# Kernel tuning notes

Measured on AMD Instinct MI355X. Metric: run time of the kernel, lower is better.

Reference implementation:

```python
import jax, jax.numpy as jnp
from jax import lax
import numpy as np

D_MODEL = 1024
BATCH = 2
SEQ = 8192
DEPTH = 4

POOL_WINDOWS = (2, 4, 8, 16)
POOL_GROUPS = 4
POOL_W = D_MODEL // 2
POOL_GC = POOL_W // POOL_GROUPS
HEAD_DIM = 64
B_HEADS = 8
B_W = B_HEADS * HEAD_DIM
IDX_HEADS = 8
IDX_DIM = 32
DSA_TOPK = 256
C_HEADS = 8
C_KV_GROUPS = 2
C_W = C_HEADS * HEAD_DIM
KVW = C_KV_GROUPS * HEAD_DIM
CMP_LEN = 32
CMP_STRIDE = 16
SLC_LEN = 64
SLC_N = 16
WIN = 512
FORCE_BONUS = 1e4
N_BRANCH = 3
QBLK = 128
LN_EPS = 1e-5
NEG = -1e30
ALPHA = (2 * DEPTH) ** 0.25
BETA = (8 * DEPTH) ** -0.25

IN_WIDTHS = (POOL_W, POOL_W,
             B_W, HEAD_DIM, HEAD_DIM, B_W,
             IDX_HEADS * IDX_DIM, IDX_DIM, IDX_HEADS,
             C_W, KVW, KVW, KVW, KVW, KVW, KVW,
             C_HEADS * 3, C_W,
             N_BRANCH * D_MODEL)
N_IN = sum(IN_WIDTHS)


def _layernorm(x, g, b):
    xf = x.astype(jnp.float32)
    mu = jnp.mean(xf, axis=-1, keepdims=True)
    var = jnp.mean(jnp.square(xf - mu), axis=-1, keepdims=True)
    return ((xf - mu) * lax.rsqrt(var + LN_EPS) * g + b).astype(x.dtype)


def _masked_softmax(s, mask):
    p = jax.nn.softmax(jnp.where(mask, s.astype(jnp.float32), NEG), axis=-1)
    return p * mask


def _pool_mixer(xa, w, b, scale):
    B_, S, _ = xa.shape
    xg = xa.reshape(B_, S, POOL_GROUPS, POOL_GC)
    c = jnp.pad(jnp.cumsum(xg.astype(jnp.float32), axis=1), ((0, 0), (1, 0), (0, 0), (0, 0)))
    pos = jnp.arange(1, S + 1, dtype=jnp.float32)
    outs = []
    for g, wnd in enumerate(POOL_WINDOWS):
        cg = c[:, :, g]
        lo = jnp.pad(cg[:, :S + 1 - wnd], ((0, 0), (wnd - 1, 0), (0, 0)))
        mean = (cg[:, 1:] - lo) / jnp.minimum(pos, float(wnd))[None, :, None]
        outs.append(mean - xg[:, :, g].astype(jnp.float32))
    pooled = jnp.stack(outs, axis=2).astype(xa.dtype)
    y = jnp.einsum('bsgc,gcd->bsgd', pooled, w) + b
    return y.reshape(B_, S, POOL_W) * scale


def _dsa_mixer(q, k, v, iq, ik, iw):
    B_, S = q.shape[:2]
    topk = min(DSA_TOPK, S // 4)
    nb = S // QBLK
    key_pos = jnp.arange(S)
    gather = jax.vmap(lambda kk, ii: kk[ii])

    def block(i):
        q0 = i * QBLK
        t = q0 + jnp.arange(QBLK)
        qb = lax.dynamic_slice_in_dim(q, q0, QBLK, axis=1)
        iqb = lax.dynamic_slice_in_dim(iq, q0, QBLK, axis=1)
        iwb = lax.dynamic_slice_in_dim(iw, q0, QBLK, axis=1)
        rel = jax.nn.relu(jnp.einsum('bthd,bsd->bths', iqb, ik))
        score = jnp.einsum('bths,bth->bts', rel, iwb).astype(jnp.float32)
        causal = key_pos[None, :] <= t[:, None]
        score = jnp.where(causal[None], score, NEG)
        _, idx = lax.top_k(score, topk)
        kg = gather(k, idx)
        vg = gather(v, idx)
        s = jnp.einsum('bthd,btkd->bthk', qb, kg) * (HEAD_DIM ** -0.5)
        valid = (idx <= t[None, :, None])[:, :, None, :]
        p = _masked_softmax(s, valid).astype(v.dtype)
        return jnp.einsum('bthk,btkd->bthd', p, vg)

    o = lax.map(block, jnp.arange(nb))
    return o.transpose(1, 0, 2, 3, 4).reshape(B_, S, B_W)


def _nsa_mixer(q, kc_tok, vc_tok, ks, vs, kw, vw, gates, pos_k, pos_v, w1k, w2k, w1v, w2v):
    B_, S = q.shape[:2]
    G, R, dh = C_KV_GROUPS, C_HEADS // C_KV_GROUPS, HEAD_DIM
    nb = S // QBLK
    n_c = (S - CMP_LEN) // CMP_STRIDE + 1
    n_s = S // SLC_LEN
    n_sel = min(SLC_N, n_s)
    nk_sel = n_sel * SLC_LEN
    c_start = jnp.arange(n_c) * CMP_STRIDE
    blk_idx = c_start[:, None] + jnp.arange(CMP_LEN)[None, :]

    def compress(tok, pos, w1, w2):
        blk = tok[:, blk_idx] + pos[:, None, :]
        blk = blk.transpose(0, 1, 3, 2, 4).reshape(B_, n_c, G, CMP_LEN * dh)
        h = jax.nn.silu(jnp.einsum('bngf,fe->bnge', blk, w1))
        return jnp.einsum('bnge,ef->bngf', h, w2)

    kcmp = compress(kc_tok, pos_k, w1k, w2k)
    vcmp = compress(vc_tok, pos_v, w1v, w2v)
    cmp_end = c_start + CMP_LEN - 1
    s_start = jnp.arange(n_s) * SLC_LEN
    overlap = ((c_start[:, None] <= s_start[None, :] + SLC_LEN - 1)
               & (cmp_end[:, None] >= s_start[None, :])).astype(jnp.float32)
    ksT = ks.transpose(0, 2, 1, 3)
    vsT = vs.transpose(0, 2, 1, 3)
    kw_pad = jnp.pad(kw, ((0, 0), (WIN, 0), (0, 0), (0, 0)))
    vw_pad = jnp.pad(vw, ((0, 0), (WIN, 0), (0, 0), (0, 0)))
    gather2 = jax.vmap(jax.vmap(lambda kk, ii: kk[ii]))
    sel_j = jnp.arange(n_s)
    scale = HEAD_DIM ** -0.5

    def block(i):
        q0 = i * QBLK
        t = q0 + jnp.arange(QBLK)
        qb = lax.dynamic_slice_in_dim(q, q0, QBLK, axis=1).reshape(B_, QBLK, G, R, dh) * scale
        s_c = jnp.einsum('btgrd,bngd->btgrn', qb, kcmp)
        m_c = (cmp_end[None, :] <= t[:, None])[None, :, None, None, :]
        p_c = _masked_softmax(s_c, m_c)
        o_c = jnp.einsum('btgrn,bngd->btgrd', p_c.astype(vcmp.dtype), vcmp)
        imp = jnp.einsum('btgrn,ns->btgs', p_c, overlap)
        blk_t = t // SLC_LEN
        forced = (sel_j[None, :] == 0) | (sel_j[None, :] == blk_t[:, None]) | (sel_j[None, :] == blk_t[:, None] - 1)
        admissible = s_start[None, :] <= t[:, None]
        imp = imp + jnp.where(forced, FORCE_BONUS, 0.0)[None, :, None, :]
        imp = jnp.where(admissible[None, :, None, :], imp, NEG)
        _, sel = lax.top_k(imp, n_sel)
        tok = (sel[..., None] * SLC_LEN + jnp.arange(SLC_LEN)).reshape(B_, QBLK, G, nk_sel)
        tokT = tok.transpose(0, 2, 1, 3).reshape(B_, G, QBLK * nk_sel)
        kg = gather2(ksT, tokT).reshape(B_, G, QBLK, nk_sel, dh)
        vg = gather2(vsT, tokT).reshape(B_, G, QBLK, nk_sel, dh)
        s_s = jnp.einsum('btgrd,bgtkd->btgrk', qb, kg)
        m_s = (tok <= t[None, :, None, None])[:, :, :, None, :]
        p_s = _masked_softmax(s_s, m_s).astype(vg.dtype)
        o_s = jnp.einsum('btgrk,bgtkd->btgrd', p_s, vg)
        kwb = lax.dynamic_slice_in_dim(kw_pad, q0, QBLK + WIN, axis=1)
        vwb = lax.dynamic_slice_in_dim(vw_pad, q0, QBLK + WIN, axis=1)
        kpos = q0 - WIN + jnp.arange(QBLK + WIN)
        m_w = (kpos[None, :] >= 0) & (kpos[None, :] <= t[:, None]) & (kpos[None, :] > t[:, None] - WIN)
        s_w = jnp.einsum('btgrd,bkgd->btgrk', qb, kwb)
        p_w = _masked_softmax(s_w, m_w[None, :, None, None, :]).astype(vwb.dtype)
        o_w = jnp.einsum('btgrk,bkgd->btgrd', p_w, vwb)
        gb = jax.nn.sigmoid(lax.dynamic_slice_in_dim(gates, q0, QBLK, axis=1)).reshape(B_, QBLK, G, R, 3)
        o = gb[..., 0:1] * o_c + gb[..., 1:2] * o_s + gb[..., 2:3] * o_w
        return o.reshape(B_, QBLK, C_W)

    o = lax.map(block, jnp.arange(nb))
    return o.transpose(1, 0, 2, 3).reshape(B_, S, C_W)


def _layer(x, w_in, b_in, pool_w, pool_b, pool_scale, pos_k, pos_v, w1k, w2k, w1v, w2v,
           w_pa, w_pb, w_pc, w_o, ln_g, ln_b):
    B_, S, _ = x.shape
    u = jnp.einsum('bsd,de->bse', x, w_in) + b_in
    points = [int(p) for p in np.cumsum(IN_WIDTHS)[:-1]]
    (a_x, a_z, b_q, b_k, b_v, b_z, i_q, i_k, i_w, c_q, c_kc, c_vc, c_ks, c_vs,
     c_kw, c_vw, c_g, c_z, g_merge) = jnp.split(u, points, axis=-1)
    y_a = _pool_mixer(a_x, pool_w, pool_b, pool_scale) * jax.nn.silu(a_z)
    y_b = _dsa_mixer(b_q.reshape(B_, S, B_HEADS, HEAD_DIM), b_k, b_v,
                     i_q.reshape(B_, S, IDX_HEADS, IDX_DIM), i_k,
                     i_w * (IDX_HEADS ** -0.5 * IDX_DIM ** -0.5)) * jax.nn.silu(b_z)
    kv = lambda t_: t_.reshape(B_, S, C_KV_GROUPS, HEAD_DIM)
    y_c = _nsa_mixer(c_q.reshape(B_, S, C_HEADS, HEAD_DIM), kv(c_kc), kv(c_vc), kv(c_ks), kv(c_vs),
                     kv(c_kw), kv(c_vw), c_g.reshape(B_, S, C_HEADS, 3),
                     pos_k, pos_v, w1k, w2k, w1v, w2v) * jax.nn.silu(c_z)
    g = jax.nn.sigmoid(g_merge).reshape(B_, S, N_BRANCH, D_MODEL)
    m = (g[:, :, 0] * jnp.einsum('bse,ed->bsd', y_a, w_pa)
         + g[:, :, 1] * jnp.einsum('bse,ed->bsd', y_b, w_pb)
         + g[:, :, 2] * jnp.einsum('bse,ed->bsd', y_c, w_pc))
    out = jnp.einsum('bsd,de->bse', m, w_o)
    return _layernorm(ALPHA * x + out, ln_g, ln_b)


def setup_inputs(seed: int = 0) -> dict:
    key = jax.random.key(seed)
    ks = jax.random.split(key, 19)
    nrm = lambda k, shape, s: jax.random.normal(k, shape, jnp.float32) * s
    L, D = DEPTH, D_MODEL
    return {
        "x": nrm(ks[0], (BATCH, SEQ, D), 1.0),
        "w_in": nrm(ks[1], (L, D, N_IN), D ** -0.5),
        "b_in": nrm(ks[2], (L, N_IN), 0.02),
        "pool_w": nrm(ks[3], (L, POOL_GROUPS, POOL_GC, POOL_GC), POOL_GC ** -0.5),
        "pool_b": nrm(ks[4], (L, POOL_GROUPS, POOL_GC), 0.02),
        "pool_scale": 1.0 + nrm(ks[5], (L, POOL_W), 0.02),
        "cmp_pos_k": nrm(ks[6], (L, CMP_LEN, HEAD_DIM), 0.1),
        "cmp_pos_v": nrm(ks[7], (L, CMP_LEN, HEAD_DIM), 0.1),
        "cmp_w1_k": nrm(ks[8], (L, CMP_LEN * HEAD_DIM, HEAD_DIM), (CMP_LEN * HEAD_DIM) ** -0.5),
        "cmp_w2_k": nrm(ks[9], (L, HEAD_DIM, HEAD_DIM), HEAD_DIM ** -0.5),
        "cmp_w1_v": nrm(ks[10], (L, CMP_LEN * HEAD_DIM, HEAD_DIM), (CMP_LEN * HEAD_DIM) ** -0.5),
        "cmp_w2_v": nrm(ks[11], (L, HEAD_DIM, HEAD_DIM), HEAD_DIM ** -0.5),
        "w_proj_a": nrm(ks[12], (L, POOL_W, D), POOL_W ** -0.5 * BETA),
        "w_proj_b": nrm(ks[13], (L, B_W, D), B_W ** -0.5 * BETA),
        "w_proj_c": nrm(ks[14], (L, C_W, D), C_W ** -0.5 * BETA),
        "w_o": nrm(ks[15], (L, D, D), D ** -0.5 * BETA),
        "ln_g": 1.0 + nrm(ks[16], (L, D), 0.02),
        "ln_b": nrm(ks[17], (L, D), 0.02),
    }


def reference(x, w_in, b_in, pool_w, pool_b, pool_scale, cmp_pos_k, cmp_pos_v, cmp_w1_k, cmp_w2_k,
              cmp_w1_v, cmp_w2_v, w_proj_a, w_proj_b, w_proj_c, w_o, ln_g, ln_b):
    h = x
    for l in range(DEPTH):
        h = _layer(h, w_in[l], b_in[l], pool_w[l], pool_b[l], pool_scale[l],
                   cmp_pos_k[l], cmp_pos_v[l], cmp_w1_k[l], cmp_w2_k[l], cmp_w1_v[l], cmp_w2_v[l],
                   w_proj_a[l], w_proj_b[l], w_proj_c[l], w_o[l], ln_g[l], ln_b[l])
    return h
```

## Files before the change

kernel.hip:

```cpp
#include <hip/hip_runtime.h>
#include <hip/hip_cooperative_groups.h>
#include <cstdio>
#include <cstdint>
namespace cg = cooperative_groups;

typedef _Float16 half_t;
typedef _Float16 h8 __attribute__((ext_vector_type(8)));
typedef _Float16 h4 __attribute__((ext_vector_type(4)));
typedef float f32x4 __attribute__((ext_vector_type(4)));
typedef float f32x16 __attribute__((ext_vector_type(16)));

#define SEQ 8192
#define DM 1024
#define NTOK 16384
#define DEPTH 4
#define NIN 7360
#define NU 7424
#define ALPHA_F 1.681792830507429f
#define NEGF (-1e30f)

#define C_AX 0
#define C_AZ 512
#define C_BQ 1024
#define C_BZ 1536
// ... 104 lines not shown
  if (n < 7328) return 2432 + (n - 7296);
  if (n < 7336) return 2464 + (n - 7328);
  if (n < 7360) return 3752 + (n - 7336);
  return -1;
}

__device__ __forceinline__ float wave_sum(float v) {
#pragma unroll
  for (int o = 32; o > 0; o >>= 1) v += __shfl_xor(v, o);
  return v;
}
__device__ __forceinline__ float sigmoidf_(float x) { return 1.f / (1.f + __expf(-x)); }
__device__ __forceinline__ float siluf_(float x) { return x / (1.f + __expf(-x)); }

template <int NI, class LA, class LB, class EP>
__device__ __forceinline__ void gemm_tile(int K, LA loadA, LB loadB, EP epi, char* smem) {
  constexpr int BN = NI * 64;
  constexpr int NB = BN / 32;
  half_t* sA = (half_t*)smem;
  half_t* sB = sA + 128 * 72;
  int tid = threadIdx.x;
  asm volatile("" : "+v"(tid));
  const int lane = tid & 63, wid = tid >> 6;
  const int wm = wid >> 1, wn = wid & 1;
  f32x16 acc[2][NI];
#pragma unroll
  for (int i = 0; i < 2; ++i)
#pragma unroll
    for (int j = 0; j < NI; ++j)
#pragma unroll
      for (int r = 0; r < 16; ++r) acc[i][j][r] = 0.f;
  const int lr = tid >> 3, lc = (tid & 7) * 8;
  uint4 ra[4], rb[NB];
#pragma unroll
  for (int i = 0; i < 4; ++i) ra[i] = loadA(lr + 32 * i, lc);
#pragma unroll
  for (int i = 0; i < NB; ++i) rb[i] = loadB(lr + 32 * i, lc);
  const int nk = K >> 6;
  for (int kt = 0; kt < nk; ++kt) {
    __syncthreads();
#pragma unroll
    for (int i = 0; i < 4; ++i) *(uint4*)&sA[(lr + 32 * i) * 72 + lc] = ra[i];
#pragma unroll
    for (int i = 0; i < NB; ++i) *(uint4*)&sB[(lr + 32 * i) * 72 + lc] = rb[i];
    __syncthreads();
    if (kt + 1 < nk) {
      const int kk = (kt + 1) * 64 + lc;
#pragma unroll
      for (int i = 0; i < 4; ++i) ra[i] = loadA(lr + 32 * i, kk);
#pragma unroll
      for (int i = 0; i < NB; ++i) rb[i] = loadB(lr + 32 * i, kk);
    }
#pragma unroll
    for (int s = 0; s < 4; ++s) {
      h8 af[2], bf[NI];
#pragma unroll
      for (int mi = 0; mi < 2; ++mi)
        af[mi] = *(const h8*)&sA[(wm * 64 + mi * 32 + (lane & 31)) * 72 + s * 16 + (lane >> 5) * 8];
#pragma unroll
      for (int ni = 0; ni < NI; ++ni)
        bf[ni] = *(const h8*)&sB[(wn * (NI * 32) + ni * 32 + (lane & 31)) * 72 + s * 16 + (lane >> 5) * 8];
#pragma unroll
      for (int mi = 0; mi < 2; ++mi)
#pragma unroll
        for (int ni = 0; ni < NI; ++ni)
          acc[mi][ni] = __builtin_amdgcn_mfma_f32_32x32x16_f16(af[mi], bf[ni], acc[mi][ni], 0, 0, 0);
    }
  }
#pragma unroll
  for (int mi = 0; mi < 2; ++mi)
#pragma unroll
    for (int ni = 0; ni < NI; ++ni)
#pragma unroll
      for (int r = 0; r < 16; ++r) {
        const int row = wm * 64 + mi * 32 + (r & 3) + 8 * (r >> 2) + 4 * (lane >> 5);
        const int col = wn * (NI * 32) + ni * 32 + (lane & 31);
        epi(mi, ni, r, row, col, acc[mi][ni][r]);
      }
}

template <class LA, class LB, class EP>
__device__ __forceinline__ void gemm_tile_big(int K, LA loadA, LB loadB, EP epi, char* smem) {
  half_t* sA = (half_t*)smem;
  half_t* sB = sA + 256 * 72;
  int tid = threadIdx.x;
  asm volatile("" : "+v"(tid));
  const int lane = tid & 63, wid = tid >> 6;
  const int wm = wid >> 1, wn = wid & 1;
  f32x16 acc[4][2];
#pragma unroll
  for (int i = 0; i < 4; ++i)
#pragma unroll
    for (int j = 0; j < 2; ++j)
#pragma unroll
      for (int r = 0; r < 16; ++r) acc[i][j][r] = 0.f;
  const int lr = tid >> 3, lc = (tid & 7) * 8;
  uint4 ra[8], rb[4];
#pragma unroll
  for (int i = 0; i < 8; ++i) ra[i] = loadA(lr + 32 * i, lc);
#pragma unroll
  for (int i = 0; i < 4; ++i) rb[i] = loadB(lr + 32 * i, lc);
  const int nk = K >> 6;
  for (int kt = 0; kt < nk; ++kt) {
    __syncthreads();
#pragma unroll
    for (int i = 0; i < 8; ++i) *(uint4*)&sA[(lr + 32 * i) * 72 + lc] = ra[i];
#pragma unroll
    for (int i = 0; i < 4; ++i) *(uint4*)&sB[(lr + 32 * i) * 72 + lc] = rb[i];
    __syncthreads();
    if (kt + 1 < nk) {
      const int kk = (kt + 1) * 64 + lc;
#pragma unroll
      for (int i = 0; i < 8; ++i) ra[i] = loadA(lr + 32 * i, kk);
#pragma unroll
      for (int i = 0; i < 4; ++i) rb[i] = loadB(lr + 32 * i, kk);
    }
#pragma unroll
    for (int s = 0; s < 4; ++s) {
      h8 af[4], bf[2];
#pragma unroll
      for (int mi = 0; mi < 4; ++mi)
        af[mi] = *(const h8*)&sA[(wm * 128 + mi * 32 + (lane & 31)) * 72 + s * 16 + (lane >> 5) * 8];
#pragma unroll
      for (int ni = 0; ni < 2; ++ni)
        bf[ni] = *(const h8*)&sB[(wn * 64 + ni * 32 + (lane & 31)) * 72 + s * 16 + (lane >> 5) * 8];
#pragma unroll
      for (int mi = 0; mi < 4; ++mi)
#pragma unroll
        for (int ni = 0; ni < 2; ++ni)
          acc[mi][ni] = __builtin_amdgcn_mfma_f32_32x32x16_f16(af[mi], bf[ni], acc[mi][ni], 0, 0, 0);
    }
  }
#pragma unroll
  for (int mi = 0; mi < 4; ++mi)
#pragma unroll
    for (int ni = 0; ni < 2; ++ni)
#pragma unroll
      for (int r = 0; r < 16; ++r) {
        const int row = wm * 128 + mi * 32 + (r & 3) + 8 * (r >> 2) + 4 * (lane >> 5);
        const int col = wn * 64 + ni * 32 + (lane & 31);
        epi(mi, ni, r, row, col, acc[mi][ni][r]);
      }
}

template <class CM>
__device__ __forceinline__ void tconv_tile(const float* __restrict__ src, int lds_, half_t* __restrict__ dst, int ldd,
                                           int n0, int k0, CM cmap, char* smem) {
  float* t = (float*)smem;
  int tid = threadIdx.x;
  asm volatile("" : "+v"(tid));
  {
    const int n = tid & 63;
    const int c = cmap(n0 + n);
#pragma unroll 4
    for (int i = 0; i < 16; ++i) {
      const int k = (tid >> 6) + 4 * i;
      t[k * 65 + n] = (c >= 0) ? src[(size_t)(k0 + k) * lds_ + c] : 0.f;
    }
  }
  __syncthreads();
#pragma unroll
  for (int i = 0; i < 2; ++i) {
    const int idx = tid + 256 * i;
    const int n = idx >> 3, kc = (idx & 7) * 8;
    h8 v;
#pragma unroll
    for (int j = 0; j < 8; ++j) v[j] = (half_t)t[(kc + j) * 65 + n];
    *(h8*)&dst[(size_t)(n0 + n) * ldd + k0 + kc] = v;
  }
  __syncthreads();
}

__device__ __forceinline__ void ln_rows(const KP& p, int lprev, bool final_) {
  int tid = threadIdx.x;
  asm volatile("" : "+v"(tid));
  const int lane = tid & 63, wid = tid >> 6;
  const int gw = blockIdx.x * 4 + wid, nw = gridDim.x * 4;
  for (int row = gw; row < NTOK; row += nw) {
    const float4* rp = (const float4*)((lprev < 0 ? p.x() : (const float*)p.u()) + (size_t)row * DM);
    float4 v[4];
    float s = 0.f;
#pragma unroll
    for (int i = 0; i < 4; ++i) {
      v[i] = rp[lane + 64 * i];
      s += v[i].x + v[i].y + v[i].z + v[i].w;
    }
    if (lprev >= 0) {
      float mu = wave_sum(s) * (1.f / DM);
      float q = 0.f;
#pragma unroll
      for (int i = 0; i < 4; ++i) {
        float a = v[i].x - mu, b = v[i].y - mu, c = v[i].z - mu, d = v[i].w - mu;
        q += a * a + b * b + c * c + d * d;
      }
      float rstd = rsqrtf(wave_sum(q) * (1.f / DM) + 1e-5f);
      const float4* g4 = (const float4*)(p.ln_g() + lprev * DM);
      const float4* b4 = (const float4*)(p.ln_b() + lprev * DM);
#pragma unroll
      for (int i = 0; i < 4; ++i) {
        float4 g = g4[lane + 64 * i], bb = b4[lane + 64 * i];
        v[i].x = (v[i].x - mu) * rstd * g.x + bb.x;
        v[i].y = (v[i].y - mu) * rstd * g.y + bb.y;
        v[i].z = (v[i].z - mu) * rstd * g.z + bb.z;
        v[i].w = (v[i].w - mu) * rstd * g.w + bb.w;
      }
    }
    if (final_) {
      float4* op = (float4*)(p.out() + (size_t)row * DM);
#pragma unroll
      for (int i = 0; i < 4; ++i) op[lane + 64 * i] = v[i];
    } else {
      float4* op = (float4*)(p.xr() + (size_t)row * DM);
      h4* hp = (h4*)(p.xh() + (size_t)row * DM);
#pragma unroll
      for (int i = 0; i < 4; ++i) {
        op[lane + 64 * i] = v[i];
        h4 hv;
        hv[0] = (half_t)v[i].x; hv[1] = (half_t)v[i].y; hv[2] = (half_t)v[i].z; hv[3] = (half_t)v[i].w;
        hp[lane + 64 * i] = hv;
      }
    }
  }
}

__device__ __forceinline__ void prep_weights(const KP& p, int l, char* smem) {
  int tid = threadIdx.x;
  asm volatile("" : "+v"(tid));
  const int total = 1856 + 384 + 256 + 16 + 64 + 2;
  for (int it = blockIdx.x; it < total; it += gridDim.x) {
    if (it < 1856) {
      const int nt = it >> 4, kt = it & 15;
      tconv_tile(p.w_in() + (size_t)l * DM * NIN, NIN, p.winT(), DM, nt * 64, kt * 64,
                 [](int n) { return orig_col(n); }, smem);
    } else if (it < 1856 + 384) {
      const int j = it - 1856;
      const int w = j >> 7, r = j & 127, nt = r >> 3, kt = r & 7;
      const float* src = (w == 0 ? p.wpa() : (w == 1 ? p.wpb() : p.wpc())) + (size_t)l * 512 * DM;
      tconv_tile(src, DM, p.wpT() + (size_t)w * DM * 512, 512, nt * 64, kt * 64, [](int n) { return n; }, smem);
    } else if (it < 1856 + 384 + 256) {
      const int j = it - 1856 - 384;
      const int nt = j >> 4, kt = j & 15;
      tconv_tile(p.wo() + (size_t)l * DM * DM, DM, p.woT(), DM, nt * 64, kt * 64, [](int n) { return n; }, smem);
    } else if (it < 1856 + 384 + 256 + 16) {
      const int j = it - 1856 - 384 - 256;
      const int g = j >> 2, nt = (j >> 1) & 1, kt = j & 1;
      tconv_tile(p.pool_w() + ((size_t)l * 4 + g) * 128 * 128, 128, p.poolT() + (size_t)g * 128 * 128, 128, nt * 64,
                 kt * 64, [](int n) { return n; }, smem);
    } else if (it < 1856 + 384 + 256 + 16 + 64) {
      const int j = it - 1856 - 384 - 256 - 16;
      const int kv = j >> 5, kt = j & 31;
      const float* src = (kv ? p.w1v() : p.w1k()) + (size_t)l * 2048 * 64;
      tconv_tile(src, 64, p.w1T() + (size_t)kv * 64 * 2048, 2048, 0, kt * 64, [](int n) { return n; }, smem);
    } else {
      const int kv = it - (1856 + 384 + 256 + 16 + 64);
      const float* w1 = (kv ? p.w1v() : p.w1k()) + (size_t)l * 2048 * 64;
      const float* pos = (kv ? p.pos_v() : p.pos_k()) + (size_t)l * 2048;
      float* red = (float*)smem;
      const int e = tid & 63, part = tid >> 6;
      float sa = 0.f, sb = 0.f, sc_ = 0.f, sd = 0.f;
      const float* wq = w1 + (size_t)part * 512 * 64 + e;
      const float* pq = pos + part * 512;
#pragma unroll 4
      for (int f = 0; f < 512; f += 4) {
        sa += pq[f] * wq[(size_t)f * 64];
        sb += pq[f + 1] * wq[(size_t)(f + 1) * 64];
        sc_ += pq[f + 2] * wq[(size_t)(f + 2) * 64];
        sd += pq[f + 3] * wq[(size_t)(f + 3) * 64];
      }
      const float s = (sa + sb) + (sc_ + sd);
      red[tid] = s;
      __syncthreads();
      if (tid < 64) p.posb()[kv * 64 + tid] = red[tid] + red[tid + 64] + red[tid + 128] + red[tid + 192];
      __syncthreads();
    }
  }
}

template <class F>
__device__ __forceinline__ void xcd_schedule(int* q, int xcc, int ngroups, int gsize, char* smem, F f) {
  int* s_item = (int*)(smem + SMEM_BYTES - 16);
#pragma unroll 1
  for (int dy = 0; dy < 8; ++dy) {
    const int y = (xcc + dy) & 7;
    for (;;) {
      if (threadIdx.x == 0) *s_item = atomicAdd(&q[y], 1);
      __syncthreads();
      const int i = *s_item;
      __syncthreads();
      const int grp = (i / gsize) * 8 + y;
      if (grp >= ngroups) break;
      f(grp, i % gsize);
    }
  }
}

__device__ __forceinline__ void phase_inproj(const KP& p, int l, char* smem, int* q, int xcc) {
  const float* bias = p.b_in() + (size_t)l * NIN;
  xcd_schedule(q, xcc, 128, 32, smem, [&](int grp, int within) __attribute__((always_inline)) {
    const int mt = (grp & 15) * 4 + (within & 3), nt = (grp >> 4) * 8 + (within >> 2);
    if (nt >= 58) return;
    const int m0 = mt * 256, n0 = nt * 128;
    const half_t* A = p.xh() + (size_t)m0 * DM;
    const half_t* B = p.winT() + (size_t)n0 * DM;
    int tidx = threadIdx.x;
    asm volatile("" : "+v"(tidx));
    const int lane = tidx & 63, wn = (tidx >> 6) & 1;
    float bv[2];
#pragma unroll
    for (int ni = 0; ni < 2; ++ni) {
      const int oc = orig_col(n0 + wn * 64 + ni * 32 + (lane & 31));
      bv[ni] = oc >= 0 ? bias[oc] : 0.f;
    }
    half_t* vT = (nt == 53) ? p.vsT() : ((nt == 55) ? p.vwT() : nullptr);
    gemm_tile_big(
        DM, [&](int r, int k) { return *(const uint4*)(A + (size_t)r * DM + k); },
        [&](int r, int k) { return *(const uint4*)(B + (size_t)r * DM + k); },
        [&](int mi, int ni, int r, int row, int col, float v) {
          const half_t hv = (half_t)(v + bv[ni]);
          const int tok = m0 + row;
          p.u()[(size_t)tok * NU + n0 + col] = hv;
          if (vT) {
            const int b = tok >> 13, t = tok & 8191;
            vT[((size_t)(b * 2 + (col >> 6)) * 64 + (col & 63)) * SEQ + t] = hv;
          }
        },
        smem);
  });
}

__device__ __forceinline__ void pool_item(const KP& p, int l, int item, char* smem) {
  const int g = item & 3, mt = item >> 2;
  const int m0 = mt * 128;
  const int wnd = 2 << g;
  const half_t* B = p.poolT() + (size_t)g * 128 * 128;
  int tidx = threadIdx.x;
  asm volatile("" : "+v"(tidx));
  const int lane = tidx & 63, wn = (tidx >> 6) & 1;
  float pb[2], ps[2];
#pragma unroll
  for (int ni = 0; ni < 2; ++ni) {
    const int d = wn * 64 + ni * 32 + (lane & 31);
    pb[ni] = p.pool_b()[(size_t)l * 512 + g * 128 + d];
    ps[ni] = p.pool_scale()[(size_t)l * 512 + g * 128 + d];
  }
  gemm_tile<2>(
      128,
      [&](int r, int k) {
        const int tok = m0 + r, t = tok & 8191;
        const int cnt = min(t + 1, wnd);
        const half_t* base = p.u() + (size_t)tok * NU + C_AX + g * 128 + k;
        float s[8];
#pragma unroll
        for (int j = 0; j < 8; ++j) s[j] = 0.f;
        h8 cur = *(const h8*)base;
        for (int q = 0; q < cnt; ++q) {
          h8 v = *(const h8*)(base - (size_t)q * NU);
#pragma unroll
          for (int j = 0; j < 8; ++j) s[j] += (float)v[j];
        }
        const float inv = 1.f / (float)cnt;
        h8 o;
#pragma unroll
        for (int j = 0; j < 8; ++j) o[j] = (half_t)(s[j] * inv - (float)cur[j]);
        return *(uint4*)&o;
      },
      [&](int r, int k) { return *(const uint4*)(B + (size_t)r * 128 + k); },
      [&](int mi, int ni, int r, int row, int col, float v) {
        const int tok = m0 + row;
        const float z = (float)p.u()[(size_t)tok * NU + C_AZ + g * 128 + col];
        p.ya()[(size_t)tok * 512 + g * 128 + col] = (half_t)((v + pb[ni]) * ps[ni] * siluf_(z));
      },
      smem);
}

__device__ __forceinline__ void compress_item(const KP& p, int l, int item, char* smem) {
  const int mt = item & 3, kv = (item >> 2) & 1, g = (item >> 3) & 1, b = item >> 4;
  int tid = threadIdx.x;
  asm volatile("" : "+v"(tid));
  const int ccol = (kv ? C_CVC : C_CKC) + g * 64;
  const half_t* ub = p.u() + (size_t)b * SEQ * NU + ccol;
  const half_t* B = p.w1T() + (size_t)kv * 64 * 2048;
  float* hid = (float*)(smem + 28672);
  const float* posb = p.posb() + kv * 64;
  gemm_tile<1>(
      2048,
      [&](int r, int k) {
        const int n = mt * 128 + r;
        if (n >= 511) return make_uint4(0, 0, 0, 0);
        const int tok = 16 * n + (k >> 6);
        return *(const uint4*)(ub + (size_t)tok * NU + (k & 63));
      },
      [&](int r, int k) { return *(const uint4*)(B + (size_t)r * 2048 + k); },
      [&](int mi, int ni, int r, int row, int col, float v) { hid[row * 65 + col] = siluf_(v + posb[col]); }, smem);
  __syncthreads();
  float* w2s = (float*)smem;
  const float* w2 = (kv ? p.w2v() : p.w2k()) + (size_t)l * 4096;
  for (int i = tid; i < 4096; i += 256) w2s[i] = w2[i];
  __syncthreads();
  {
    const int n = tid >> 1, fh = (tid & 1) * 32;
    float acc[32];
#pragma unroll
    for (int f = 0; f < 32; ++f) acc[f] = 0.f;
    for (int e = 0; e < 64; ++e) {
      const float hv = hid[n * 65 + e];
#pragma unroll
      for (int f = 0; f < 32; ++f) acc[f] += hv * w2s[e * 64 + fh + f];
    }
    const int ng = mt * 128 + n;
    const bool valid = ng < 511;
    if (kv == 0) {
      half_t* dst = p.kcmp() + ((size_t)(b * 2 + g) * 512 + ng) * 64 + fh;
#pragma unroll
      for (int f = 0; f < 32; ++f) dst[f] = valid ? (half_t)acc[f] : (half_t)0.f;
    } else {
      half_t* dst = p.vcmpT() + ((size_t)(b * 2 + g) * 64 + fh) * 512 + ng;
#pragma unroll
      for (int f = 0; f < 32; ++f) dst[(size_t)f * 512] = valid ? (half_t)acc[f] : (half_t)0.f;
    }
  }
  __syncthreads();
}

#ifndef DSA_CAP
#define DSA_CAP 128
#endif
__device__ __forceinline__ void dsa_item(const KP& p, int b, int tile, char* smem) {
  const int t0 = tile * 16;
  int tid = threadIdx.x;
  asm volatile("" : "+v"(tid));
  const int lane = tid & 63, wid = tid >> 6;
  uint32_t* hist = (uint32_t*)smem;
  unsigned long long* cand = (unsigned long long*)(smem + 16384);
  unsigned short* sel = (unsigned short*)(smem + 32768);
  unsigned long long* pfx = (unsigned long long*)(smem + 40960);
  unsigned long long* tkey = pfx + 16;
  int* need = (int*)(tkey + 16);
  int* state = need + 16;
  int* cnt = state + 16;
  int* ccnt = cnt + 16;
  int* pf16 = ccnt + 16;
  int* ovf = pf16 + 16;
  int* nrem = ovf + 16;
  float* pbuf = (float*)smem + wid * 2048;

  const half_t* ub = p.u() + (size_t)b * SEQ * NU;
  const int mytok = lane & 15, hq = lane >> 4;
  const int myt = t0 + mytok;
  if (tid < 16) {
    const int t = t0 + tid;
    pfx[tid] = 0ull; tkey[tid] = 0ull; need[tid] = 256; state[tid] = (t < 256) ? 0 : 1; cnt[tid] = 0; ccnt[tid] = 0;
    pf16[tid] = 0; ovf[tid] = 0;
  }
  if (tid < 8) nrem[tid] = 0;
  h8 qf[8], qlh, qll;
  float iw[8];
  {
    const half_t* qrow = ub + (size_t)myt * NU;
#pragma unroll
    for (int h = 0; h < 8; ++h) qf[h] = *(const h8*)(qrow + C_IQ + h * 32 + hq * 8);
    const h8 w8 = *(const h8*)(qrow + C_IW);
#pragma unroll
    for (int h = 0; h < 8; ++h) iw[h] = (float)w8[h] * 0.03125f;
#pragma unroll
    for (int e = 0; e < 8; ++e) {
      float a = 0.f;
#pragma unroll
      for (int h = 0; h < 8; ++h) a += iw[h] * (float)qf[h][e];
      const half_t hi = (half_t)a;
      qlh[e] = hi;
      qll[e] = (half_t)(a - (float)hi);
    }
  }
  __syncthreads();
  const int nkt = (t0 + 16 + 31) >> 5;

  auto loadk = [&](int kt, h8* a) __attribute__((always_inline)) {
#pragma unroll
    for (int i = 0; i < 2; ++i)
      a[i] = *(const h8*)(ub + (size_t)(kt * 32 + i * 16 + (lane & 15)) * NU + C_IK + hq * 8);
  };
  auto scores = [&](const h8* a, float* sc) __attribute__((always_inline)) {
#pragma unroll
    for (int i = 0; i < 2; ++i) {
      f32x4 acc = {0.f, 0.f, 0.f, 0.f};
      acc = __builtin_amdgcn_mfma_f32_16x16x32_f16(a[i], qll, acc, 0, 0, 0);
      acc = __builtin_amdgcn_mfma_f32_16x16x32_f16(a[i], qlh, acc, 0, 0, 0);
#pragma unroll
      for (int h = 0; h < 8; ++h) {
        f32x4 d = {0.f, 0.f, 0.f, 0.f};
        d = __builtin_amdgcn_mfma_f32_16x16x32_f16(a[i], qf[h], d, 0, 0, 0);
#pragma unroll
        for (int r = 0; r < 4; ++r) acc[r] = __builtin_fmaf(__builtin_fabsf(d[r]), iw[h], acc[r]);
      }
#pragma unroll
      for (int r = 0; r < 4; ++r) sc[i * 4 + r] = acc[r];
    }
  };
  auto skey = [&](float s) __attribute__((always_inline)) -> uint32_t {
    s = s + 0.f;
    const uint32_t u_ = __float_as_uint(s);
    return (u_ & 0x80000000u) ? ~u_ : (u_ | 0x80000000u);
  };
  auto mkkey = [&](float s, int key) __attribute__((always_inline)) -> unsigned long long {
    s = s + 0.f;
    uint32_t u_ = __float_as_uint(s);
    u_ = (u_ & 0x80000000u) ? ~u_ : (u_ | 0x80000000u);
    return ((unsigned long long)u_ << 16) | (unsigned long long)(8191 - key);
  };
  auto run_level = [&](int level) __attribute__((always_inline)) {
    const int shift = 40 - 8 * level;
    for (int i = tid; i < 4096; i += 256) hist[i] = 0u;
    __syncthreads();
    {
      const unsigned long long mypfx = pfx[mytok];
      const bool act = state[mytok] == 1;
      h8 na[2];
      if (wid < nkt) loadk(wid, na);
      for (int kt = wid; kt < nkt; kt += 4) {
        h8 ca[2];
#pragma unroll
        for (int i = 0; i < 2; ++i) ca[i] = na[i];
        loadk(kt + 4 < nkt ? kt + 4 : kt, na);
        float sc[8];
        scores(ca, sc);
        if (act) {
#pragma unroll
          for (int q = 0; q < 8; ++q) {
            const int key = kt * 32 + (q >> 2) * 16 + 4 * hq + (q & 3);
            if (key <= myt) {
              if (level < 2) {
                const uint32_t u32 = skey(sc[q]);
                if (level == 0) atomicAdd(&hist[mytok * 256 + (int)(u32 >> 24)], 1u);
                else if ((u32 >> 24) == (uint32_t)mypfx) atomicAdd(&hist[mytok * 256 + (int)((u32 >> 16) & 255u)], 1u);
              } else {
                const unsigned long long k48 = mkkey(sc[q], key);
                if ((k48 >> (shift + 8)) == mypfx)
                  atomicAdd(&hist[mytok * 256 + (int)((k48 >> shift) & 255ull)], 1u);
              }
            }
          }
        }
      }
    }
    __syncthreads();
    {
      int rem = 0;
      for (int j = 0; j < 4; ++j) {
        const int tk = wid * 4 + j;
        if (state[tk] != 1) continue;
        const uint32_t* hrow = hist + tk * 256;
        const uint4 hv = *(const uint4*)&hrow[252 - 4 * lane];
        const int c = (int)(hv.x + hv.y + hv.z + hv.w);
        int cum = c;
#pragma unroll
        for (int o = 1; o < 64; o <<= 1) {
          int v = __shfl_up(cum, o);
          if (lane >= o) cum += v;
        }
        const int nd = need[tk];
        const unsigned long long mask = __ballot(cum >= nd);
        const int L = mask ? (int)__builtin_ctzll(mask) : 63;
        int running = cum - c, bstar, cb;
        if (running + (int)hv.w >= nd) { bstar = 255 - 4 * lane; cb = hv.w; }
        else {
          running += hv.w;
          if (running + (int)hv.z >= nd) { bstar = 254 - 4 * lane; cb = hv.z; }
          else {
            running += hv.z;
            if (running + (int)hv.y >= nd) { bstar = 253 - 4 * lane; cb = hv.y; }
            else { running += hv.y; bstar = 252 - 4 * lane; cb = hv.x; }
          }
        }
        running = __shfl(running, L); bstar = __shfl(bstar, L); cb = __shfl(cb, L);
        const int nd2 = nd - running;
        const bool fin = (cb == nd2) || (level == 5);
        if (lane == 0) {
          const unsigned long long np = (pfx[tk] << 8) | (unsigned long long)bstar;
          if (fin) { state[tk] = 0; tkey[tk] = np << shift; }
          else { need[tk] = nd2; pfx[tk] = np; }
        }
        if (!fin) rem++;
      }
      if (lane == 0 && rem) atomicAdd(&nrem[level], rem);
    }
    __syncthreads();
  };

  run_level(0);
  run_level(1);
  {
    const int st0 = state[mytok];
    const unsigned long long mytk = tkey[mytok];
    const unsigned long long myp16 = pfx[mytok];
    h8 na[2];
    if (wid < nkt) loadk(wid, na);
    for (int kt = wid; kt < nkt; kt += 4) {
      h8 ca[2];
#pragma unroll
      for (int i = 0; i < 2; ++i) ca[i] = na[i];
      loadk(kt + 4 < nkt ? kt + 4 : kt, na);
      float sc[8];
      scores(ca, sc);
#pragma unroll
      for (int q = 0; q < 8; ++q) {
        const int key = kt * 32 + (q >> 2) * 16 + 4 * hq + (q & 3);
        if (key <= myt) {
          const uint32_t u32 = skey(sc[q]);
          bool take, isc = false;
          if (st0 == 0) take = (((unsigned long long)u32 << 16) | (unsigned long long)(8191 - key)) >= mytk;
          else {
            const uint32_t p16 = u32 >> 16;
            take = p16 > (uint32_t)myp16;
            isc = p16 == (uint32_t)myp16;
          }
          if (take) {
            const int pos = atomicAdd(&cnt[mytok], 1);
            if (pos < 256) sel[mytok * 256 + pos] = (unsigned short)key;
          } else if (isc) {
            const int pos = atomicAdd(&ccnt[mytok], 1);
            if (pos < DSA_CAP) cand[mytok * 128 + pos] = ((unsigned long long)u32 << 16) | (unsigned long long)(8191 - key);
          }
        }
      }
    }
  }
  __syncthreads();
  {
    int nov = 0;
    for (int j = 0; j < 4; ++j) {
      const int tk = wid * 4 + j;
      if (state[tk] != 1) continue;
      const int nc = ccnt[tk];
      if (nc > DSA_CAP) {
        nov++;
        if (lane == 0) { ovf[tk] = 1; pf16[tk] = (int)pfx[tk]; }
        continue;
      }
      const int nd = need[tk];
      const unsigned long long k0 = (lane < nc) ? cand[tk * 128 + lane] : 0ull;
      const unsigned long long k1 = (lane + 64 < nc) ? cand[tk * 128 + lane + 64] : 0ull;
      int r0 = 0, r1 = 0;
      for (int q = 0; q < nc; ++q) {
        const unsigned long long kq = cand[tk * 128 + q];
        r0 += (kq > k0) ? 1 : 0;
        r1 += (kq > k1) ? 1 : 0;
      }
      if (lane < nc && r0 < nd) {
        const int pos = atomicAdd(&cnt[tk], 1);
        if (pos < 256) sel[tk * 256 + pos] = (unsigned short)(8191 - (int)(k0 & 0xFFFFull));
      }
      if (lane + 64 < nc && r1 < nd) {
        const int pos = atomicAdd(&cnt[tk], 1);
        if (pos < 256) sel[tk * 256 + pos] = (unsigned short)(8191 - (int)(k1 & 0xFFFFull));
      }
      if (lane == 0) state[tk] = 2;
    }
    if (lane == 0 && nov) atomicAdd(&nrem[6], nov);
  }
  __syncthreads();
  if (nrem[6] != 0) {
    for (int level = 2; level < 6; ++level) {
      run_level(level);
      if (nrem[level] == 0) break;
    }
    {
      const bool mine = ovf[mytok] != 0;
      const unsigned long long mytk = tkey[mytok];
      const unsigned long long myp16 = (unsigned long long)(unsigned)pf16[mytok];
      h8 na[2];
      if (wid < nkt) loadk(wid, na);
      for (int kt = wid; kt < nkt; kt += 4) {
        h8 ca[2];
#pragma unroll
        for (int i = 0; i < 2; ++i) ca[i] = na[i];
        loadk(kt + 4 < nkt ? kt + 4 : kt, na);
        float sc[8];
        scores(ca, sc);
        if (mine) {
#pragma unroll
          for (int q = 0; q < 8; ++q) {
            const int key = kt * 32 + (q >> 2) * 16 + 4 * hq + (q & 3);
            if (key <= myt) {
              const unsigned long long k48 = mkkey(sc[q], key);
              if ((k48 >> 32) == myp16 && k48 >= mytk) {
                const int pos = atomicAdd(&cnt[mytok], 1);
                if (pos < 256) sel[mytok * 256 + pos] = (unsigned short)key;
              }
            }
          }
        }
      }
    }
    __syncthreads();
  }
  for (int j = 0; j < 4; ++j) {
    const int tk = wid * 4 + j;
    const int t = t0 + tk;
    const int nsel = min(cnt[tk], 256);
    const half_t* urow = ub + (size_t)t * NU;
    const int col = lane & 15;
    h8 q0, q1;
#pragma unroll
    for (int e = 0; e < 8; ++e) { q0[e] = (half_t)0.f; q1[e] = (half_t)0.f; }
    if (col < 8) {
      q0 = *(const h8*)(urow + C_BQ + col * 64 + hq * 8);
      q1 = *(const h8*)(urow + C_BQ + col * 64 + 32 + hq * 8);
    }
    float mx = NEGF;
#pragma unroll 1
    for (int mg = 0; mg < 2; ++mg) {
#pragma unroll
      for (int mm = 0; mm < 8; ++mm) {
        const int m = mg * 8 + mm;
        const int pos = m * 16 + col;
        const int s = (pos < nsel) ? (int)sel[tk * 256 + pos] : 0;
        const half_t* kp = ub + (size_t)s * NU + C_BK + hq * 8;
        const h8 a0 = *(const h8*)kp, a1 = *(const h8*)(kp + 32);
        f32x4 d = {0.f, 0.f, 0.f, 0.f};
        d = __builtin_amdgcn_mfma_f32_16x16x32_f16(a0, q0, d, 0, 0, 0);
        d = __builtin_amdgcn_mfma_f32_16x16x32_f16(a1, q1, d, 0, 0, 0);
#pragma unroll
        for (int r = 0; r < 4; ++r) {
          const int pp = m * 16 + hq * 4 + r;
          const float v = (pp < nsel) ? d[r] * 0.125f : NEGF;
          mx = fmaxf(mx, v);
          if (col < 8) pbuf[pp * 8 + col] = v;
        }
      }
    }
    mx = fmaxf(mx, __shfl_xor(mx, 16));
    mx = fmaxf(mx, __shfl_xor(mx, 32));
    const float mxh = __shfl(mx, lane & 7);
    __builtin_amdgcn_wave_barrier();
    float sum = 0.f;
#pragma unroll 4
    for (int k = 0; k < 32; ++k) {
      const int i = lane + 64 * k;
      const float v = pbuf[i];
      const float e = (v > -1e29f) ? __expf(v - mxh) : 0.f;
      pbuf[i] = e;
      sum += e;
    }
    sum += __shfl_xor(sum, 8);
    sum += __shfl_xor(sum, 16);
    sum += __shfl_xor(sum, 32);
    const float inv = 1.f / sum;
    __builtin_amdgcn_wave_barrier();
    {
      const int rs = lane >> 3, dc = lane & 7;
      float acc[8][8];
#pragma unroll
      for (int h = 0; h < 8; ++h)
#pragma unroll
        for (int e = 0; e < 8; ++e) acc[h][e] = 0.f;
#pragma unroll 1
      for (int g8 = 0; g8 < 4; ++g8) {
        h8 vv[8];
#pragma unroll
        for (int i = 0; i < 8; ++i) {
          const int pos = (g8 * 8 + i) * 8 + rs;
          const int s = (pos < nsel) ? (int)sel[tk * 256 + pos] : 0;
          vv[i] = *(const h8*)(ub + (size_t)s * NU + C_BV + dc * 8);
        }
#pragma unroll
        for (int i = 0; i < 8; ++i) {
          const int pos = (g8 * 8 + i) * 8 + rs;
          const f32x4 pa = *(const f32x4*)&pbuf[pos * 8];
          const f32x4 pb = *(const f32x4*)&pbuf[pos * 8 + 4];
          float vf[8];
#pragma unroll
          for (int e = 0; e < 8; ++e) vf[e] = (float)vv[i][e];
#pragma unroll
          for (int e = 0; e < 8; ++e) {
            acc[0][e] += pa[0] * vf[e]; acc[1][e] += pa[1] * vf[e]; acc[2][e] += pa[2] * vf[e]; acc[3][e] += pa[3] * vf[e];
            acc[4][e] += pb[0] * vf[e]; acc[5][e] += pb[1] * vf[e]; acc[6][e] += pb[2] * vf[e]; acc[7][e] += pb[3] * vf[e];
          }
        }
      }
      half_t* yrow = p.yb() + (size_t)(b * SEQ + t) * 512;
#pragma unroll
      for (int h = 0; h < 8; ++h) {
        const float invh = __shfl(inv, h);
        h8 ov;
        const h8 z8 = *(const h8*)(urow + C_BZ + h * 64 + dc * 8);
#pragma unroll
        for (int e = 0; e < 8; ++e) {
          float a = acc[h][e];
          a += __shfl_xor(a, 8);
          a += __shfl_xor(a, 16);
          a += __shfl_xor(a, 32);
          ov[e] = (half_t)(a * invh * siluf_((float)z8[e]));
        }
        if (rs == h) *(h8*)(yrow + h * 64 + dc * 8) = ov;
      }
    }
    __builtin_amdgcn_wave_barrier();
  }
  __syncthreads();
}

__device__ __forceinline__ void phase2(const KP& p, int l, char* smem, int* q, int xcc) {
  xcd_schedule(q, xcc, 32, 1, smem, [&](int grp, int) __attribute__((always_inline)) { compress_item(p, l, grp, smem); });
  xcd_schedule(q + 8, xcc, 1024, 1, smem, [&](int grp, int) __attribute__((always_inline)) {
    const int y = grp & 7, k = grp >> 3;
    dsa_item(p, y & 1, 511 - (k * 4 + (y >> 1)), smem);
  });
  xcd_schedule(q + 16, xcc, 512, 1, smem, [&](int grp, int) __attribute__((always_inline)) { pool_item(p, l, grp, smem); });
}

struct DState {
  float m, l;
  f32x16 o[2];
};
#define MLOW (-1e4f)
__device__ __forceinline__ void ds_reset(DState& st) {
  st.m = MLOW; st.l = 0.f;
#pragma unroll
  for (int dt = 0; dt < 2; ++dt)
#pragma unroll
    for (int r = 0; r < 16; ++r) st.o[dt][r] = 0.f;
}
typedef unsigned int u32x4 __attribute__((ext_vector_type(4)));
typedef unsigned int u32x2 __attribute__((ext_vector_type(2)));
struct StageRegs {
  u32x4 k0, k1, v0, v1;
};
template <bool HASV>
__device__ __forceinline__ void load_stage(StageRegs& r, const half_t* __restrict__ Kb, int ldk,
                                           const half_t* __restrict__ VT, int ldv, int key0, int tid) {
  const int row = tid >> 3, c = tid & 7;
  r.k0 = *(const u32x4*)(Kb + (size_t)(key0 + row) * ldk + c * 8);
  r.k1 = *(const u32x4*)(Kb + (size_t)(key0 + row + 32) * ldk + c * 8);
  if (HASV) {
    r.v0 = *(const u32x4*)(VT + (size_t)row * ldv + key0 + c * 8);
    r.v1 = *(const u32x4*)(VT + (size_t)(row + 32) * ldv + key0 + c * 8);
  }
}
template <bool HASV>
__device__ __forceinline__ void write_stage(const StageRegs& r, half_t* Ks, half_t* Vs, int tid) {
  const int row = tid >> 3, c = tid & 7;
  *(u32x4*)&Ks[row * 72 + c * 8] = r.k0;
  *(u32x4*)&Ks[(row + 32) * 72 + c * 8] = r.k1;
  if (HASV) {
    const int ks = c >> 1, a = c & 1;
    u32x2 lo, hi;
    lo[0] = r.v0[0]; lo[1] = r.v0[1]; hi[0] = r.v0[2]; hi[1] = r.v0[3];
    *(u32x2*)&Vs[row * 72 + ks * 16 + a * 4] = lo;
    *(u32x2*)&Vs[row * 72 + ks * 16 + 8 + a * 4] = hi;
// ... 481 lines not shown
```

Measured before the change: 7.081 ms.

## Speculatively build second-level top-k histogram during first pass to skip rescan

While the DSA indexer's first radix-select pass builds the top-byte histogram, it also fills a packed 16-bit second-byte histogram for three likely top-byte buckets (0xBE-0xC0). Tokens whose selected prefix lands in those buckets skip the second full key-scoring pass, which then runs only if some token falls outside them. The change also batches the pooling-window loads eight at a time and splits the transpose-convert gather into separate load and store loops for more memory-level parallelism. It costs extra shared memory and atomics in pass one, and relies on the score distribution usually falling in the guessed buckets. A DSA_ATT_REP macro, defaulting to 1, is added for timing the attention loop.

New measurement: 6.958 ms. About the same (-1.7%).

```diff
diff --git a/kernel.hip b/kernel.hip
--- a/kernel.hip
+++ b/kernel.hip
@@ -280,10 +280,16 @@
   {
     const int n = tid & 63;
     const int c = cmap(n0 + n);
-#pragma unroll 4
+    float tv[16];
+#pragma unroll
     for (int i = 0; i < 16; ++i) {
       const int k = (tid >> 6) + 4 * i;
-      t[k * 65 + n] = (c >= 0) ? src[(size_t)(k0 + k) * lds_ + c] : 0.f;
+      tv[i] = (c >= 0) ? src[(size_t)(k0 + k) * lds_ + c] : 0.f;
+    }
+#pragma unroll
+    for (int i = 0; i < 16; ++i) {
+      const int k = (tid >> 6) + 4 * i;
+      t[k * 65 + n] = tv[i];
     }
   }
   __syncthreads();
@@ -481,10 +487,21 @@
 #pragma unroll
         for (int j = 0; j < 8; ++j) s[j] = 0.f;
         h8 cur = *(const h8*)base;
-        for (int q = 0; q < cnt; ++q) {
-          h8 v = *(const h8*)(base - (size_t)q * NU);
-#pragma unroll
-          for (int j = 0; j < 8; ++j) s[j] += (float)v[j];
+        for (int q0 = 0; q0 < wnd; q0 += 8) {
+          h8 v[8];
+#pragma unroll
+          for (int i = 0; i < 8; ++i) {
+            const int qq = q0 + i;
+            if (qq < cnt) v[i] = *(const h8*)(base - (size_t)qq * NU);
+            else {
+#pragma unroll
+              for (int j = 0; j < 8; ++j) v[i][j] = (half_t)0.f;
+            }
+          }
+#pragma unroll
+          for (int i = 0; i < 8; ++i)
+#pragma unroll
+            for (int j = 0; j < 8; ++j) s[j] += (float)v[i][j];
         }
         const float inv = 1.f / (float)cnt;
         h8 o;
@@ -570,6 +587,8 @@
   int* pf16 = ccnt + 16;
   int* ovf = pf16 + 16;
   int* nrem = ovf + 16;
+  int* fastf = nrem + 8;
+  uint32_t* h1w = (uint32_t*)(smem + 43008);
   float* pbuf = (float*)smem + wid * 2048;
 
   const half_t* ub = p.u() + (size_t)b * SEQ * NU;
@@ -581,6 +600,8 @@
     pf16[tid] = 0; ovf[tid] = 0;
   }
   if (tid < 8) nrem[tid] = 0;
+  if (tid < 16) fastf[tid] = 0;
+  for (int i = tid; i < 6144; i += 256) h1w[i] = 0u;
   h8 qf[8], qlh, qll;
   float iw[8];
   {
@@ -636,13 +657,48 @@
     u_ = (u_ & 0x80000000u) ? ~u_ : (u_ | 0x80000000u);
     return ((unsigned long long)u_ << 16) | (unsigned long long)(8191 - key);
   };
-  auto run_level = [&](int level) __attribute__((always_inline)) {
+  auto scan_token = [&](int tk, int level) __attribute__((always_inline)) -> bool {
+    const int shift = 40 - 8 * level;
+    const uint32_t* hrow = hist + tk * 256;
+    const uint4 hv = *(const uint4*)&hrow[252 - 4 * lane];
+    const int c = (int)(hv.x + hv.y + hv.z + hv.w);
+    int cum = c;
+#pragma unroll
+    for (int o = 1; o < 64; o <<= 1) {
+      int v = __shfl_up(cum, o);
+      if (lane >= o) cum += v;
+    }
+    const int nd = need[tk];
+    const unsigned long long mask = __ballot(cum >= nd);
+    const int L = mask ? (int)__builtin_ctzll(mask) : 63;
+    int running = cum - c, bstar, cb;
+    if (running + (int)hv.w >= nd) { bstar = 255 - 4 * lane; cb = hv.w; }
+    else {
+      running += hv.w;
+      if (running + (int)hv.z >= nd) { bstar = 254 - 4 * lane; cb = hv.z; }
+      else {
+        running += hv.z;
+        if (running + (int)hv.y >= nd) { bstar = 253 - 4 * lane; cb = hv.y; }
+        else { running += hv.y; bstar = 252 - 4 * lane; cb = hv.x; }
+      }
+    }
+    running = __shfl(running, L); bstar = __shfl(bstar, L); cb = __shfl(cb, L);
+    const int nd2 = nd - running;
+    const bool fin = (cb == nd2) || (level == 5);
+    if (lane == 0) {
+      const unsigned long long np = (pfx[tk] << 8) | (unsigned long long)bstar;
+      if (fin) { state[tk] = 0; tkey[tk] = np << shift; }
+      else { need[tk] = nd2; pfx[tk] = np; }
+    }
+    return fin;
+  };
+  auto run_level = [&](int level, bool fillx) __attribute__((always_inline)) {
     const int shift = 40 - 8 * level;
     for (int i = tid; i < 4096; i += 256) hist[i] = 0u;
     __syncthreads();
     {
       const unsigned long long mypfx = pfx[mytok];
-      const bool act = state[mytok] == 1;
+      const bool act = state[mytok] == 1 && fastf[mytok] == 0;
       h8 na[2];
       if (wid < nkt) loadk(wid, na);
       for (int kt = wid; kt < nkt; kt += 4) {
@@ -659,8 +715,17 @@
             if (key <= myt) {
               if (level < 2) {
                 const uint32_t u32 = skey(sc[q]);
-                if (level == 0) atomicAdd(&hist[mytok * 256 + (int)(u32 >> 24)], 1u);
-                else if ((u32 >> 24) == (uint32_t)mypfx) atomicAdd(&hist[mytok * 256 + (int)((u32 >> 16) & 255u)], 1u);
+                if (level == 0) {
+                  const uint32_t b8 = u32 >> 24;
+                  atomicAdd(&hist[mytok * 256 + (int)b8], 1u);
+                  if (fillx) {
+                    const uint32_t ix = b8 - 0xBEu;
+                    if (ix < 3u) {
+                      const uint32_t e16 = (ix * 16u + (uint32_t)mytok) * 256u + ((u32 >> 16) & 255u);
+                      atomicAdd(&h1w[e16 >> 1], (e16 & 1u) ? 65536u : 1u);
+                    }
+                  }
+                } else if ((u32 >> 24) == (uint32_t)mypfx) atomicAdd(&hist[mytok * 256 + (int)((u32 >> 16) & 255u)], 1u);
               } else {
                 const unsigned long long k48 = mkkey(sc[q], key);
                 if ((k48 >> (shift + 8)) == mypfx)
@@ -676,47 +741,39 @@
       int rem = 0;
       for (int j = 0; j < 4; ++j) {
         const int tk = wid * 4 + j;
-        if (state[tk] != 1) continue;
-        const uint32_t* hrow = hist + tk * 256;
-        const uint4 hv = *(const uint4*)&hrow[252 - 4 * lane];
-        const int c = (int)(hv.x + hv.y + hv.z + hv.w);
-        int cum = c;
-#pragma unroll
-        for (int o = 1; o < 64; o <<= 1) {
-          int v = __shfl_up(cum, o);
-          if (lane >= o) cum += v;
-        }
-        const int nd = need[tk];
-        const unsigned long long mask = __ballot(cum >= nd);
-        const int L = mask ? (int)__builtin_ctzll(mask) : 63;
-        int running = cum - c, bstar, cb;
-        if (running + (int)hv.w >= nd) { bstar = 255 - 4 * lane; cb = hv.w; }
-        else {
-          running += hv.w;
-          if (running + (int)hv.z >= nd) { bstar = 254 - 4 * lane; cb = hv.z; }
-          else {
-            running += hv.z;
-            if (running + (int)hv.y >= nd) { bstar = 253 - 4 * lane; cb = hv.y; }
-            else { running += hv.y; bstar = 252 - 4 * lane; cb = hv.x; }
-          }
-        }
-        running = __shfl(running, L); bstar = __shfl(bstar, L); cb = __shfl(cb, L);
-        const int nd2 = nd - running;
-        const bool fin = (cb == nd2) || (level == 5);
-        if (lane == 0) {
-          const unsigned long long np = (pfx[tk] << 8) | (unsigned long long)bstar;
-          if (fin) { state[tk] = 0; tkey[tk] = np << shift; }
-          else { need[tk] = nd2; pfx[tk] = np; }
-        }
-        if (!fin) rem++;
+        if (state[tk] != 1 || fastf[tk] != 0) continue;
+        if (!scan_token(tk, level)) rem++;
       }
       if (lane == 0 && rem) atomicAdd(&nrem[level], rem);
     }
     __syncthreads();
   };
 
-  run_level(0);
-  run_level(1);
+  run_level(0, true);
+  if (tid < 16) {
+    const int b0 = (int)pfx[tid];
+    const int f = (state[tid] == 1 && b0 >= 0xBE && b0 <= 0xC0) ? 1 : 0;
+    fastf[tid] = f;
+    if (state[tid] == 1 && !f) atomicAdd(&nrem[7], 1);
+  }
+  __syncthreads();
+  if (nrem[7] != 0) run_level(1, false);
+  for (int j = 0; j < 4; ++j) {
+    const int tk = wid * 4 + j;
+    if (state[tk] != 1 || fastf[tk] == 0) continue;
+    const uint32_t ix = (uint32_t)pfx[tk] - 0xBEu;
+    const unsigned short* hx = (const unsigned short*)h1w + (ix * 16u + (uint32_t)tk) * 256u;
+    const ushort4 c4 = *(const ushort4*)&hx[4 * lane];
+    uint4 w4;
+    w4.x = c4.x; w4.y = c4.y; w4.z = c4.z; w4.w = c4.w;
+    *(uint4*)&hist[tk * 256 + 4 * lane] = w4;
+    __builtin_amdgcn_wave_barrier();
+    scan_token(tk, 1);
+  }
+  __syncthreads();
+  if (tid < 16) fastf[tid] = 0;
+  __syncthreads();
+
   {
     const int st0 = state[mytok];
     const unsigned long long mytk = tkey[mytok];
@@ -789,7 +846,7 @@
   __syncthreads();
   if (nrem[6] != 0) {
     for (int level = 2; level < 6; ++level) {
-      run_level(level);
+      run_level(level, false);
       if (nrem[level] == 0) break;
     }
     {
@@ -822,7 +879,11 @@
     }
     __syncthreads();
   }
-  for (int j = 0; j < 4; ++j) {
+#ifndef DSA_ATT_REP
+#define DSA_ATT_REP 1
+#endif
+  for (int jr = 0; jr < 4 * DSA_ATT_REP; ++jr) {
+    const int j = jr & 3;
     const int tk = wid * 4 + j;
     const int t = t0 + tk;
     const int nsel = min(cnt[tk], 256);
```
